# Kernel tuning notes

Hardware: AMD Instinct MI355X
Metric: run time of the kernel (lower is better)

The kernel has to match this reference:

```python
"""Two-layer interleaved hybrid decoder trunk.

Layer 0: pre-RMSNorm -> stick-breaking attention (strictly causal, no positional
         encoding) -> residual; pre-RMSNorm -> causal depthwise-conv gated MLP -> residual.
Layer 1: pre-RMSNorm -> DSA-style sparse attention (lightning indexer, top-k key
         gather, QK-norm + rotary, causal) -> residual; pre-RMSNorm -> conv gated MLP -> residual.

Input  x: (BATCH, SEQ, D_MODEL) float32
Output  : (BATCH, SEQ, D_MODEL)
"""
import math
import jax, jax.numpy as jnp
from jax import lax

D_MODEL = 2048
BATCH = 4
SEQ = 2048
DEPTH = 2

N_MIXERS = 2
N_HEADS = 16
HEAD_DIM = D_MODEL // N_HEADS
DSA_KV_HEADS = 4
DSA_GROUP = N_HEADS // DSA_KV_HEADS
IDX_HEADS = 16
IDX_DIM = 128
TOPK_MAX = 256
Q_BLOCK = 128
D_FF = 5632
CONV_WIDTH = 3
ROPE_THETA = 10000.0
NORM_EPS = 1e-6
N_A_LAYERS = (DEPTH + 1) // 2
N_B_LAYERS = DEPTH // 2

DSA_Q_COLS = N_HEADS * HEAD_DIM
DSA_KV_COLS = DSA_KV_HEADS * HEAD_DIM
DSA_QI_COLS = IDX_HEADS * IDX_DIM
DSA_KI_COLS = IDX_DIM
DSA_WI_COLS = IDX_HEADS
DSA_IN_COLS = DSA_Q_COLS + 2 * DSA_KV_COLS + DSA_QI_COLS + DSA_KI_COLS + DSA_WI_COLS


def _rmsnorm(x, g):
    xf = x.astype(jnp.float32)
    y = xf * lax.rsqrt(jnp.mean(xf * xf, axis=-1, keepdims=True) + NORM_EPS)
    return (y * g.astype(jnp.float32)).astype(x.dtype)


def _rope_tables(seq_len, dim):
    inv_freq = 1.0 / (ROPE_THETA ** (jnp.arange(0, dim, 2, dtype=jnp.float32) / dim))
    ang = jnp.arange(seq_len, dtype=jnp.float32)[:, None] * inv_freq[None, :]
    return jnp.cos(ang), jnp.sin(ang)


def _rope(x, cos, sin):
    half = x.shape[-1] // 2
    shp = (x.shape[1],) + (1,) * (x.ndim - 3) + (half,)
    c = cos.reshape(shp).astype(x.dtype)
    s = sin.reshape(shp).astype(x.dtype)
    x1, x2 = x[..., :half], x[..., half:]
    return jnp.concatenate([x1 * c - x2 * s, x2 * c + x1 * s], axis=-1)


def _stick_breaking_attention(h, w_qkv, w_o):
    B, S, _ = h.shape
    qkv = (h @ w_qkv).reshape(B, S, 3, N_HEADS, HEAD_DIM)
    q = qkv[:, :, 0].transpose(0, 2, 1, 3)
    k = qkv[:, :, 1].transpose(0, 2, 1, 3)
    v = qkv[:, :, 2].transpose(0, 2, 1, 3)
    nb = S // Q_BLOCK
    q_blocks = q.reshape(B, N_HEADS, nb, Q_BLOCK, HEAD_DIM).transpose(2, 0, 1, 3, 4)
    s_pos = jnp.arange(S)
    scale = 1.0 / math.sqrt(HEAD_DIM)

    def one_block(args):
        qb, bi = args
        t_pos = bi * Q_BLOCK + jnp.arange(Q_BLOCK)
        z = jnp.einsum('bhtd,bhsd->bhts', qb, k).astype(jnp.float32) * scale
        mask = (s_pos[None, :] < t_pos[:, None])[None, None]
        neg_log_1m_beta = jnp.where(mask, jax.nn.softplus(z), 0.0)
        between = lax.cumsum(neg_log_1m_beta, axis=3, reverse=True) - neg_log_1m_beta
        log_a = jax.nn.log_sigmoid(z) - between
        a = jnp.where(mask, jnp.exp(log_a), 0.0)
        return jnp.einsum('bhts,bhsd->bhtd', a.astype(v.dtype), v)

    out = lax.map(one_block, (q_blocks, jnp.arange(nb)))
    out = out.transpose(1, 0, 3, 2, 4).reshape(B, S, N_HEADS * HEAD_DIM)
    return out @ w_o


def _dsa_attention(h, w_in, q_norm_g, k_norm_g, ik_norm_g, w_o):
    B, S, _ = h.shape
    proj = h @ w_in
    o0 = DSA_Q_COLS
    o1 = o0 + DSA_KV_COLS
    o2 = o1 + DSA_KV_COLS
    o3 = o2 + DSA_QI_COLS
    o4 = o3 + DSA_KI_COLS
    q = proj[..., :o0].reshape(B, S, N_HEADS, HEAD_DIM)
    k = proj[..., o0:o1].reshape(B, S, DSA_KV_HEADS, HEAD_DIM)
    v = proj[..., o1:o2].reshape(B, S, DSA_KV_HEADS, HEAD_DIM)
    qi = proj[..., o2:o3].reshape(B, S, IDX_HEADS, IDX_DIM)
    ki = proj[..., o3:o4]
    wi = proj[..., o4:]

    cos, sin = _rope_tables(S, HEAD_DIM)
    q = _rope(_rmsnorm(q, q_norm_g), cos, sin)
    k = _rope(_rmsnorm(k, k_norm_g), cos, sin)
    cos_i, sin_i = _rope_tables(S, IDX_DIM)
    qi = _rope(qi, cos_i, sin_i)
    ki = _rope(_rmsnorm(ki, ik_norm_g), cos_i, sin_i)

    topk = min(TOPK_MAX, S // 4)
    nb = S // Q_BLOCK
    q_b = q.reshape(B, nb, Q_BLOCK, N_HEADS, HEAD_DIM).swapaxes(0, 1)
    qi_b = qi.reshape(B, nb, Q_BLOCK, IDX_HEADS, IDX_DIM).swapaxes(0, 1)
    wi_b = wi.reshape(B, nb, Q_BLOCK, IDX_HEADS).swapaxes(0, 1)
    s_pos = jnp.arange(S)
    b_idx = jnp.arange(B)[:, None, None]
    idx_scale = 1.0 / math.sqrt(IDX_DIM)
    head_w_scale = 1.0 / math.sqrt(IDX_HEADS)
    attn_scale = 1.0 / math.sqrt(HEAD_DIM)

    def one_block(args):
        qb, qib, wib, bi = args
        t_pos = bi * Q_BLOCK + jnp.arange(Q_BLOCK)
        logits = jnp.einsum('bthe,bse->bths', qib, ki).astype(jnp.float32) * idx_scale
        score = jnp.einsum('bths,bth->bts', jax.nn.relu(logits),
                           wib.astype(jnp.float32)) * head_w_scale
        admissible = (s_pos[None, :] <= t_pos[:, None])[None]
        score = jnp.where(admissible, score, -jnp.inf)
        _, sel = lax.top_k(score, topk)
        k_sel = k[b_idx, sel]
        v_sel = v[b_idx, sel]
        valid = sel <= t_pos[None, :, None]
        qg = qb.reshape(B, Q_BLOCK, DSA_KV_HEADS, DSA_GROUP, HEAD_DIM)
        s = jnp.einsum('btgrd,btkgd->btgrk', qg, k_sel).astype(jnp.float32) * attn_scale
        s = jnp.where(valid[:, :, None, None, :], s, -jnp.inf)
        p = jax.nn.softmax(s, axis=-1)
        o = jnp.einsum('btgrk,btkgd->btgrd', p.astype(v.dtype), v_sel)
        return o.reshape(B, Q_BLOCK, N_HEADS * HEAD_DIM)

    out = lax.map(one_block, (q_b, qi_b, wi_b, jnp.arange(nb)))
    out = out.swapaxes(0, 1).reshape(B, S, N_HEADS * HEAD_DIM)
    return out @ w_o


def _conv_ffn(h, w_up, conv_w, conv_b, w_down):
    u = h @ w_up
    S = u.shape[1]
    up = jnp.pad(u, ((0, 0), (CONV_WIDTH - 1, 0), (0, 0)))
    c = conv_b
    for j in range(CONV_WIDTH):
        c = c + up[:, j:j + S] * conv_w[j]
    gate, val = jnp.split(c, 2, axis=-1)
    return (jax.nn.silu(gate) * val) @ w_down


def setup_inputs(seed: int = 0) -> dict:
    key = jax.random.key(seed)
    ks = jax.random.split(key, 16)
    f32 = jnp.float32

    def nrm(k, shape, fan_in):
        return jax.random.normal(k, shape, f32) * (fan_in ** -0.5)

    def gain(k, shape):
        return 1.0 + 0.02 * jax.random.normal(k, shape, f32)

    return {
        "x": jax.random.normal(ks[0], (BATCH, SEQ, D_MODEL), f32),
        "attn_norm_g": gain(ks[1], (DEPTH, D_MODEL)),
        "ffn_norm_g": gain(ks[2], (DEPTH, D_MODEL)),
        "sb_w_qkv": nrm(ks[3], (N_A_LAYERS, D_MODEL, 3 * N_HEADS * HEAD_DIM), D_MODEL),
        "sb_w_o": nrm(ks[4], (N_A_LAYERS, N_HEADS * HEAD_DIM, D_MODEL), N_HEADS * HEAD_DIM),
        "dsa_w_in": nrm(ks[5], (N_B_LAYERS, D_MODEL, DSA_IN_COLS), D_MODEL),
        "dsa_q_norm_g": gain(ks[6], (N_B_LAYERS, HEAD_DIM)),
        "dsa_k_norm_g": gain(ks[7], (N_B_LAYERS, HEAD_DIM)),
        "dsa_ik_norm_g": gain(ks[8], (N_B_LAYERS, IDX_DIM)),
        "dsa_w_o": nrm(ks[9], (N_B_LAYERS, N_HEADS * HEAD_DIM, D_MODEL), N_HEADS * HEAD_DIM),
        "ffn_w_up": nrm(ks[10], (DEPTH, D_MODEL, 2 * D_FF), D_MODEL),
        "ffn_conv_w": nrm(ks[11], (DEPTH, CONV_WIDTH, 2 * D_FF), CONV_WIDTH),
        "ffn_conv_b": 0.01 * jax.random.normal(ks[12], (DEPTH, 2 * D_FF), f32),
        "ffn_w_down": nrm(ks[13], (DEPTH, D_FF, D_MODEL), D_FF),
    }


def reference(x, attn_norm_g, ffn_norm_g, sb_w_qkv, sb_w_o, dsa_w_in, dsa_q_norm_g,
              dsa_k_norm_g, dsa_ik_norm_g, dsa_w_o, ffn_w_up, ffn_conv_w, ffn_conv_b,
              ffn_w_down):
    for i in range(DEPTH):
        h = _rmsnorm(x, attn_norm_g[i])
        j = i // N_MIXERS
        if i % N_MIXERS == 0:
            mix = _stick_breaking_attention(h, sb_w_qkv[j], sb_w_o[j])
        else:
            mix = _dsa_attention(h, dsa_w_in[j], dsa_q_norm_g[j], dsa_k_norm_g[j],
                                 dsa_ik_norm_g[j], dsa_w_o[j])
        x = x + mix
        h = _rmsnorm(x, ffn_norm_g[i])
        x = x + _conv_ffn(h, ffn_w_up[i], ffn_conv_w[i], ffn_conv_b[i], ffn_w_down[i])
    return x
```

## Files before the change

kernel.hip:

```cpp
#include <hip/hip_runtime.h>
#include <hip/hip_cooperative_groups.h>
#include <cstdio>
#include <cstdint>
namespace cg = cooperative_groups;

#ifndef HOST_REP_PHASE
#define HOST_REP_PHASE -1
#endif
#ifndef HOST_REP_EXTRA
#define HOST_REP_EXTRA 0
#endif
#ifndef MK_ONE_LAUNCH
#define MK_ONE_LAUNCH 1
#endif

#define LAS __attribute__((address_space(3)))
typedef unsigned short bf16_t;
typedef short bf16x8 __attribute__((ext_vector_type(8)));
typedef short s16x4 __attribute__((ext_vector_type(4)));
typedef float f32x4 __attribute__((ext_vector_type(4)));
typedef float f32x2 __attribute__((ext_vector_type(2)));
typedef float f32x16 __attribute__((ext_vector_type(16)));
typedef unsigned u32x4 __attribute__((ext_vector_type(4)));
typedef unsigned u32x2 __attribute__((ext_vector_type(2)));
// ... 208 lines not shown
            PG8_BAR; PG8_WAIT_L(0); PG8_MMA(0, 1, At, B1); PG8_BAR;
            PG8_LDA(At, 1, 1); PG8_STAGE(PG8_SA(1, 0), a3, voffA);
            PG8_BAR; PG8_WAIT_L(0); PG8_MMA(1, 0, At, B0); PG8_BAR; PG8_SCHED;
            PG8_STAGE(PG8_SB(1, 1), b3 + hstep, voffB);
            PG8_WAIT_V(6); PG8_BAR; PG8_MMA(1, 1, At, B1); PG8_BAR;
            }
        }
        if constexpr (ALIGN_EPI) { if (wr == 0) PG8_BAR; }
        { int fr_ = fr, fq_ = fq; asm volatile("" : "+v"(fr_), "+v"(fq_)); E(acc, cur, wr, wc, fr_, fq_); }
        if (!has_next) break;
#pragma unroll
        for (int a = 0; a < 2; ++a)
#pragma unroll
            for (int b = 0; b < 2; ++b)
#pragma unroll
                for (int m = 0; m < 4; ++m)
#pragma unroll
                    for (int n = 0; n < 2; ++n) acc[a][b][m][n] = (f32x4){0.f, 0.f, 0.f, 0.f};
        cur = nxt; cA = nA; cB = nB; ++ui;
        if constexpr (ALIGN_EPI) { if (wr == 1) PG8_BAR; }
    }
    PG8_WAIT_V(0);
    if constexpr (!ALIGN_EPI) { if (wr == 0) PG8_BAR; }
    PG8_BAR;
#undef PG8_SA
#undef PG8_SB
#undef PG8_STAGE
#undef PG8_LDA
#undef PG8_LDB
#undef PG8_MMA
#undef PG8_WAIT_V
#undef PG8_WAIT_L
#undef PG8_BAR
#undef PG8_SCHED
}
}
using pg8::Unit;
typedef f32x4 AccT[2][2][4][2];

struct EpiQKV {
    static constexpr bool PERM = true;
    unsigned char* ws;
    __device__ __forceinline__ void operator()(const AccT& acc, const Unit& u, int wr, int wc, int fr, int fq) const {
        const int row0 = u.pm * 256 + wr * 64 + fr, kind = u.pn >> 3, colt = (u.pn & 7) * 256 + wc * 32 + 8 * fq;
        if (kind == 0) {
            bf16_t* base = (bf16_t*)(ws + WS_Q);
#pragma unroll
            for (int ai = 0; ai < 2; ++ai)
#pragma unroll
                for (int m = 0; m < 4; ++m) { bf16_t* rowp = base + (size_t)(row0 + ai * 128 + m * 16) * DM + colt;
#pragma unroll
                    for (int bj = 0; bj < 2; ++bj) { const f32x4 v0 = acc[ai][bj][m][0] * QSCALE, v1 = acc[ai][bj][m][1] * QSCALE;
                        u32x4 w; w.x = pk2(v0[0], v0[1]); w.y = pk2(v0[2], v0[3]); w.z = pk2(v1[0], v1[1]); w.w = pk2(v1[2], v1[3]);
                        *(u32x4*)(rowp + bj * 128) = w; } }
        } else if (kind == 1) {
            bf16_t* KF = (bf16_t*)(ws + WS_K);
#pragma unroll
            for (int ai = 0; ai < 2; ++ai)
#pragma unroll
                for (int m = 0; m < 4; ++m) { const int row = row0 + ai * 128 + m * 16, b = row >> 11, st = row & 2047;
#pragma unroll
                    for (int bj = 0; bj < 2; ++bj) { const int c0 = colt + bj * 128, h = c0 >> 7, d0 = c0 & 127;
                        const size_t idx = ((((size_t)(b * NH + h) * 64 + (st >> 5)) * 8 + (d0 >> 4)) * 64 + (st & 31) + 32 * ((d0 >> 3) & 1)) * 8;
                        const f32x4 v0 = acc[ai][bj][m][0], v1 = acc[ai][bj][m][1];
                        u32x4 w; w.x = pk2(v0[0], v0[1]); w.y = pk2(v0[2], v0[3]); w.z = pk2(v1[0], v1[1]); w.w = pk2(v1[2], v1[3]);
                        *(u32x4*)(KF + idx) = w; } }
        } else {
            bf16_t* VF = (bf16_t*)(ws + WS_VT);
#pragma unroll
            for (int ai = 0; ai < 2; ++ai)
#pragma unroll
                for (int m = 0; m < 4; ++m) { const int row = row0 + ai * 128 + m * 16, b = row >> 11, st = row & 2047, k32 = st & 31, kk = k32 & 15;
                    const int slot = 4 * (kk >> 3) + (kk & 3), lhi = 32 * ((kk >> 2) & 1), s2 = k32 >> 4;
#pragma unroll
                    for (int bj = 0; bj < 2; ++bj) { const int c0 = colt + bj * 128, h = c0 >> 7, d0 = c0 & 127;
                        bf16_t* p = VF + (((((size_t)(b * NH + h) * 64 + (st >> 5)) * 4 + (d0 >> 5)) * 2 + s2) * 64 + (d0 & 31) + lhi) * 8 + slot;
#pragma unroll
                        for (int n = 0; n < 2; ++n)
#pragma unroll
                            for (int j = 0; j < 4; ++j) p[(4 * n + j) * 8] = f2bf(acc[ai][bj][m][n][j]); } }
        }
    }
};
struct EpiRes {
    static constexpr bool PERM = true;
    const float* res; float* out; bf16_t* outb; float* part;
    __device__ __forceinline__ void operator()(const AccT& acc, const Unit& u, int wr, int wc, int fr, int fq) const {
        const int row0 = u.pm * 256 + wr * 64 + fr, col0 = u.pn * 256 + wc * 32 + 8 * fq;
        f32x4 rb[2][4];
#define ER_LOAD(buf, g) do { const size_t off_ = (size_t)(row0 + ((g) >> 2) * 128 + ((g) & 3) * 16) * DM + col0; \
            rb[buf][0] = *(const f32x4*)(res + off_); rb[buf][1] = *(const f32x4*)(res + off_ + 4); rb[buf][2] = *(const f32x4*)(res + off_ + 128); rb[buf][3] = *(const f32x4*)(res + off_ + 132); } while (0)
        ER_LOAD(0, 0);
#pragma unroll
        for (int g = 0; g < 8; ++g) {
            const int ai = g >> 2, m = g & 3, cur = g & 1;
            if (g + 1 < 8) ER_LOAD(cur ^ 1, g + 1);
            const int row = row0 + ai * 128 + m * 16; const size_t off = (size_t)row * DM + col0; float ss = 0.f;
#pragma unroll
            for (int bj = 0; bj < 2; ++bj) {
                const f32x4 v0 = acc[ai][bj][m][0] + rb[cur][2 * bj], v1 = acc[ai][bj][m][1] + rb[cur][2 * bj + 1];
                *(f32x4*)(out + off + bj * 128) = v0; *(f32x4*)(out + off + bj * 128 + 4) = v1;
                if (outb) { u32x4 w; w.x = pk2(v0[0], v0[1]); w.y = pk2(v0[2], v0[3]); w.z = pk2(v1[0], v1[1]); w.w = pk2(v1[2], v1[3]); *(u32x4*)(outb + off + bj * 128) = w; }
                ss += (v0[0] * v0[0] + v0[1] * v0[1]) + (v0[2] * v0[2] + v0[3] * v0[3]) + (v1[0] * v1[0] + v1[1] * v1[1]) + (v1[2] * v1[2] + v1[3] * v1[3]); }
            if (part) { ss += __shfl_xor(ss, 16); ss += __shfl_xor(ss, 32); if (fq == 0) part[(size_t)row * 32 + u.pn * 4 + wc] = ss; }
        }
#undef ER_LOAD
    }
};
struct EpiUp {
    static constexpr bool PERM = true;
    bf16_t* U; const float* part;
    __device__ __forceinline__ void operator()(const AccT& acc, const Unit& u, int wr, int wc, int fr, int fq) const {
        const int row0 = u.pm * 256 + wr * 64 + fr, col0 = u.pn * 256 + wc * 32 + 8 * fq;
#pragma unroll
        for (int ai = 0; ai < 2; ++ai)
#pragma unroll
            for (int m = 0; m < 4; ++m) { const int row = row0 + ai * 128 + m * 16; const float rs = row_rstd(part, row, fq); bf16_t* rowp = U + (size_t)row * NUP + col0;
#pragma unroll
                for (int bj = 0; bj < 2; ++bj) { const f32x4 v0 = acc[ai][bj][m][0] * rs, v1 = acc[ai][bj][m][1] * rs;
                    u32x4 w; w.x = pk2(v0[0], v0[1]); w.y = pk2(v0[2], v0[3]); w.z = pk2(v1[0], v1[1]); w.w = pk2(v1[2], v1[3]);
                    *(u32x4*)(rowp + bj * 128) = w; } }
    }
};
__device__ __forceinline__ float dpp_ror1(float v) { return __int_as_float(__builtin_amdgcn_update_dpp(0, __float_as_int(v), 0x121, 0xf, 0xf, false)); }
__device__ __forceinline__ float dpp_ror2(float v) { return __int_as_float(__builtin_amdgcn_update_dpp(0, __float_as_int(v), 0x122, 0xf, 0xf, false)); }
struct EpiUpConv {
    static constexpr bool PERM = true;
    bf16_t* ACT; const float* part; const float* cw; const float* cb; LAS float* hal;
    __device__ __forceinline__ void operator()(AccT& acc, const Unit& u, int wr, int wc, int fr, int fq) const {
        const int grow0 = 254 * u.pm - 2 + wr * 64 + fr;
#pragma unroll
        for (int ai = 0; ai < 2; ++ai)
#pragma unroll
            for (int m = 0; m < 4; ++m) { const int grow = grow0 + ai * 128 + m * 16; const int rowc = grow < 0 ? 0 : (grow >= MTOK ? MTOK - 1 : grow);
                const float rs = row_rstd(part, rowc, fq);
#pragma unroll
                for (int bj = 0; bj < 2; ++bj) { acc[ai][bj][m][0] *= rs; acc[ai][bj][m][1] *= rs; } }
        const int colw = wc * 32 + 8 * fq;
        if (fr >= 14) {
#pragma unroll
            for (int ai = 0; ai < 2; ++ai)
#pragma unroll
                for (int bj = 0; bj < 2; ++bj)
#pragma unroll
                    for (int n = 0; n < 2; ++n) *(LAS f32x4*)(hal + ((ai * 2 + wr) * 2 + (fr - 14)) * 256 + bj * 128 + colw + 4 * n) = acc[ai][bj][3][n];
        }
        asm volatile("s_waitcnt lgkmcnt(0)" ::: "memory"); __builtin_amdgcn_s_barrier(); asm volatile("" ::: "memory");
#pragma unroll
        for (int n = 0; n < 2; ++n) {
            const int ch = u.pn * 128 + colw + 4 * n;
            f32x4 w[2][3], bb[2];
#pragma unroll
            for (int bj = 0; bj < 2; ++bj) { bb[bj] = *(const f32x4*)(cb + bj * FF + ch);
#pragma unroll
                for (int t = 0; t < 3; ++t) w[bj][t] = *(const f32x4*)(cw + (size_t)t * NUP + bj * FF + ch); }
#pragma unroll
            for (int ai = 0; ai < 2; ++ai)
#pragma unroll
                for (int m = 0; m < 4; ++m) {
                    const int lrow = ai * 128 + wr * 64 + m * 16 + fr, grow = 254 * u.pm - 2 + lrow, pos = grow & 2047;
                    f32x4 cv[2];
#pragma unroll
                    for (int bj = 0; bj < 2; ++bj) {
                        const f32x4 cur = acc[ai][bj][m][n];
                        f32x4 q1, q2;
                        if (m > 0) { const f32x4 pv = acc[ai][bj][m - 1][n];
#pragma unroll
                            for (int e = 0; e < 4; ++e) { q1[e] = dpp_ror1(pv[e]); q2[e] = dpp_ror2(pv[e]); } }
                        else { const int slab = ai * 2 + wr - 1; f32x4 h1 = (f32x4){0.f, 0.f, 0.f, 0.f}, h2 = h1;
                            if (slab >= 0) { h1 = *(const LAS f32x4*)(hal + (slab * 2 + 1) * 256 + bj * 128 + colw + 4 * n); h2 = *(const LAS f32x4*)(hal + (slab * 2) * 256 + bj * 128 + colw + 4 * n); }
                            q1 = h1; q2 = (fr == 1) ? h1 : h2; }
                        f32x4 c = bb[bj];
#pragma unroll
                        for (int e = 0; e < 4; ++e) { const float r1 = dpp_ror1(cur[e]), r2 = dpp_ror2(cur[e]);
                            const float p1 = fr >= 1 ? r1 : q1[e], p2 = fr >= 2 ? r2 : q2[e];
                            float v = c[e] + w[bj][2][e] * cur[e];
                            if (pos >= 1) v += w[bj][1][e] * p1;
                            if (pos >= 2) v += w[bj][0][e] * p2;
                            c[e] = v; }
                        cv[bj] = c;
                    }
                    float a4[4];
#pragma unroll
                    for (int e = 0; e < 4; ++e) { const float gx = cv[0][e]; a4[e] = gx * __builtin_amdgcn_rcpf(1.0f + __expf(-gx)) * cv[1][e]; }
                    if (lrow >= 2 && grow < MTOK) { u32x2 o; o.x = pk2(a4[0], a4[1]); o.y = pk2(a4[2], a4[3]); *(u32x2*)(ACT + (size_t)grow * FF + ch) = o; }
// ... 44 lines not shown
                if (wc == 0) {
#pragma unroll
                    for (int ai = 0; ai < 2; ++ai)
#pragma unroll
                        for (int m = 0; m < 4; ++m) { const int row = row0 + ai * 128 + m * 16; *(f32x4*)(WI + (size_t)row * 16 + 4 * fq) = acc_in[ai][bj][m][0] * rs[ai][m]; } }
            } else {
                const bool norm = (hh < 20) || (hh == 40);
                const float* g = (const float*)(ws + WS_GAIN) + (hh < 16 ? 0 : (hh < 20 ? 128 : 256));
                f32x4 g0 = (f32x4){1.f, 1.f, 1.f, 1.f}, g1 = g0;
                if (norm) { g0 = *(const f32x4*)(g + dl); g1 = *(const f32x4*)(g + dl + 64); }
                size_t boff; int ld, cb;
                if (hh < 16) { boff = WS_Q; ld = DM; cb = hh * HD; } else if (hh < 20) { boff = WS_KD; ld = KVH * HD; cb = (hh - 16) * HD; }
                else if (hh < 40) { boff = WS_QI; ld = DM; cb = (hh - 24) * HD; } else { boff = WS_KI; ld = HD; cb = 0; }
                bf16_t* base = (bf16_t*)(ws + boff);
                const float osc = hh < 16 ? QSCALE : 1.0f;
#pragma unroll
                for (int ai = 0; ai < 2; ++ai)
#pragma unroll
                    for (int m = 0; m < 4; ++m) { const int lrow = ai * 128 + wr * 64 + m * 16 + fr, row = u.pm * 256 + lrow, pos = row & 2047;
                        float sc = rs[ai][m];
                        if (norm) { const f32x4 t = *(const LAS f32x4*)(scr + lrow * 8 + bj * 4); sc *= 1.0f / sqrtf(((t[0] + t[1]) + (t[2] + t[3])) * (1.0f / HD) + NORM_EPS); }
                        sc *= osc;
                        const f32x4 c = *(const f32x4*)(ropeC + pos * 64 + dl), sn = *(const f32x4*)(ropeS + pos * 64 + dl);
                        const f32x4 y0 = acc_in[ai][bj][m][0] * g0 * sc, y1 = acc_in[ai][bj][m][1] * g1 * sc;
                        const f32x4 o0 = y0 * c - y1 * sn, o1 = y1 * c + y0 * sn;
                        bf16_t* rp = base + (size_t)row * ld + cb + dl;
                        u32x2 w0, w1; w0.x = pk2(o0[0], o0[1]); w0.y = pk2(o0[2], o0[3]); w1.x = pk2(o1[0], o1[1]); w1.y = pk2(o1[2], o1[3]);
                        *(u32x2*)rp = w0; *(u32x2*)(rp + 64) = w1; }
            }
        }
    }
};

enum { WM_PLAIN = 0, WM_UP = 1, WM_IN = 2 };
__device__ __forceinline__ int colmap(int kind, int np) {
    if (kind == WM_UP) { const int pn = np >> 8, bj = (np >> 7) & 1, q = np & 127; return bj * FF + 128 * pn + q; }
    if (kind == WM_IN) { const int hh = np >> 7, p = np & 127, d = 16 * (p >> 5) + (p & 15) + 64 * ((p >> 4) & 1);
        if (hh < 41) return hh * 128 + d; return (p < 16) ? (5248 + p) : -1; }
    return np;
}
struct WJ { const float* W; const float* gain; bf16_t* WT; int K, N, NP, kind, local; };
__device__ __forceinline__ void tr_load(const WJ& j, int lane, f32x4 (&v)[16]) {
    const int nblk = j.NP / 64, kb = j.local / nblk, nb = j.local - kb * nblk, k0 = 64 * kb, n0 = 64 * nb;
    const int src = colmap(j.kind, n0 + 4 * (lane & 15)), rg = lane >> 4;
    const float* p = j.W + (size_t)(k0 + rg) * j.N + (src >= 0 ? src : 0);
#pragma unroll
    for (int i = 0; i < 16; ++i) { v[i] = *(const f32x4*)(p + (size_t)(4 * i) * j.N); if (src < 0) v[i] = (f32x4){0.f, 0.f, 0.f, 0.f}; }
}
__device__ __forceinline__ void tr_process(const WJ& j, int lane, const f32x4 (&v)[16], LAS float* scr) {
    const int nblk = j.NP / 64, kb = j.local / nblk, nb = j.local - kb * nblk, k0 = 64 * kb, n0 = 64 * nb;
    const int rg = lane >> 4, cg = lane & 15;
    float gl = 1.0f; if (j.gain) gl = j.gain[k0 + lane];
#pragma unroll
    for (int i = 0; i < 16; ++i) { const int kk = 4 * i + rg; const float g = __shfl(gl, kk); LAS float* d = scr + kk * 65 + 4 * cg;
        d[0] = v[i][0] * g; d[1] = v[i][1] * g; d[2] = v[i][2] * g; d[3] = v[i][3] * g; }
    asm volatile("s_waitcnt lgkmcnt(0)" ::: "memory");
    const int c = lane & 7;
#pragma unroll
    for (int jj = 0; jj < 8; ++jj) { const int n = (lane >> 3) + 8 * jj; const LAS float* s = scr + (8 * c) * 65 + n;
        u32x4 o; o.x = pk2(s[0 * 65], s[1 * 65]); o.y = pk2(s[2 * 65], s[3 * 65]); o.z = pk2(s[4 * 65], s[5 * 65]); o.w = pk2(s[6 * 65], s[7 * 65]);
        *(u32x4*)(j.WT + (size_t)(n0 + n) * j.K + k0 + 8 * c) = o; }
    asm volatile("s_waitcnt lgkmcnt(0)" ::: "memory");
}

struct Args {
    const float* x; const float* attn_g; const float* ffn_g; const float* w_qkv; const float* w_o0; const float* w_in;
    const float* qn_g; const float* kn_g; const float* ikn_g; const float* w_o1; const float* w_up; const float* conv_w; const float* conv_b; const float* w_down;
    float* out; unsigned char* ws; int ph_lo, ph_hi;
};

constexpr int WI0 = 32 * 96, WI1 = WI0 + 32 * 32, WI2 = WI1 + 32 * 84, WI3 = WI2 + 32 * 32, WI4 = WI3 + 32 * 176, WI5 = WI4 + 32 * 176, WI6 = WI5 + 88 * 32, WI7 = WI6 + 88 * 32;
__device__ __forceinline__ WJ wj_decode(const Args& a, int it) {
    unsigned char* ws = a.ws; WJ j;
    if (it < WI0)      j = WJ{a.w_qkv, nullptr, (bf16_t*)(ws + WS_WQKV), DM, NQKV, NQKV, WM_PLAIN, it};
    else if (it < WI1) j = WJ{a.w_o0, nullptr, (bf16_t*)(ws + WS_WO0), DM, DM, DM, WM_PLAIN, it - WI0};
    else if (it < WI2) j = WJ{a.w_in, a.attn_g + DM, (bf16_t*)(ws + WS_WIN), DM, NIN, NINP, WM_IN, it - WI1};
    else if (it < WI3) j = WJ{a.w_o1, nullptr, (bf16_t*)(ws + WS_WO1), DM, DM, DM, WM_PLAIN, it - WI2};
    else if (it < WI4) j = WJ{a.w_up, a.ffn_g, (bf16_t*)(ws + WS_WUP), DM, NUP, NUP, WM_UP, it - WI3};
    else if (it < WI5) j = WJ{a.w_up + (size_t)DM * NUP, a.ffn_g + DM, (bf16_t*)(ws + WS_WUP + 44 * MiB), DM, NUP, NUP, WM_UP, it - WI4};
    else if (it < WI6) j = WJ{a.w_down, nullptr, (bf16_t*)(ws + WS_WDN), FF, DM, DM, WM_PLAIN, it - WI5};
    else               j = WJ{a.w_down + (size_t)FF * DM, nullptr, (bf16_t*)(ws + WS_WDN + 22 * MiB), FF, DM, DM, WM_PLAIN, it - WI6};
    return j;
}
__device__ __forceinline__ void convert_items(const Args& a, LAS float* scr, int lo, int hi, int vw, int nvw, int lane) {
    int it = lo + vw;
    if (it >= hi) return;
    f32x4 va[16], vb[16];
    WJ ja = wj_decode(a, it), jb = ja;
    tr_load(ja, lane, va);
    for (;;) {
        int nx = it + nvw; bool hn = nx < hi;
        if (hn) { jb = wj_decode(a, nx); tr_load(jb, lane, vb); }
        tr_process(ja, lane, va, scr);
        if (!hn) break;
        it = nx; nx = it + nvw; hn = nx < hi;
        if (hn) { ja = wj_decode(a, nx); tr_load(ja, lane, va); }
        tr_process(jb, lane, vb, scr);
        if (!hn) break;
        it = nx;
    }
}
struct Offload { int g_up, g_in; bool up0, in1, up1; };
__device__ __forceinline__ Offload make_offload(int G) {
    Offload o; const int u_up = 33 * (NUP / 256), u_in = (MTOK / 256) * (NINP / 256);
    const int r_up = (u_up + G - 1) / G, r_in = (u_in + G - 1) / G;
    o.g_up = (u_up + r_up - 1) / r_up; o.g_in = (u_in + r_in - 1) / r_in;
    o.up0 = (G - o.g_up) >= 8; o.up1 = o.up0; o.in1 = (G - o.g_in) >= 16;
    return o;
}
__device__ __forceinline__ void prologue_phase(const Args& a, LAS unsigned char* lds, int gw, int ngw, int wave, int lane, const Offload& offl) {
    unsigned char* ws = a.ws;
    LAS float* scr = (LAS float*)(lds + wave * 16640);
    convert_items(a, scr, 0, WI1, gw, ngw, lane);
    convert_items(a, scr, WI3, WI4, gw, ngw, lane);
    if (!offl.up0) { convert_items(a, scr, WI5, WI6, gw, ngw, lane); convert_items(a, scr, WI1, WI2, gw, ngw, lane); }
    if (!offl.in1) { convert_items(a, scr, WI2, WI3, gw, ngw, lane); convert_items(a, scr, WI4, WI5, gw, ngw, lane); }
    if (!offl.up1) { convert_items(a, scr, WI6, WI7, gw, ngw, lane); }
    bf16_t* XB = (bf16_t*)(ws + WS_XB);
    for (int m = gw; m < MTOK; m += ngw) {
        const f32x4* xr = (const f32x4*)(a.x + (size_t)m * DM) + lane;
        f32x4 v[8]; float s = 0.f;
#pragma unroll
        for (int j = 0; j < 8; ++j) { v[j] = xr[64 * j]; s += (v[j].x * v[j].x + v[j].y * v[j].y) + (v[j].z * v[j].z + v[j].w * v[j].w); }
        const float rstd = 1.0f / sqrtf(wave_sum(s) * (1.0f / DM) + NORM_EPS);
        u32x2* o8 = (u32x2*)(XB + (size_t)m * DM) + lane;
#pragma unroll
        for (int j = 0; j < 8; ++j) { const f32x4 g = ((const f32x4*)a.attn_g)[lane + 64 * j]; u32x2 w; w.x = pk2(v[j].x * rstd * g.x, v[j].y * rstd * g.y); w.y = pk2(v[j].z * rstd * g.z, v[j].w * rstd * g.w); o8[64 * j] = w; }
    }
    if (gw == 0) { float* gn = (float*)(ws + WS_GAIN); for (int i = lane; i < 128; i += 64) { gn[i] = a.qn_g[i]; gn[128 + i] = a.kn_g[i]; gn[256 + i] = a.ikn_g[i]; } }
    float* rc = (float*)(ws + WS_ROPE); float* rsn = rc + SEQ * 64;
    for (int i = gw * 64 + lane; i < SEQ * 64; i += ngw * 64) {
        const int pos = i >> 6, fi = i & 63;
        const float inv_freq = (float)(1.0 / exp2((double)fi * (2.0 / 128.0) * 13.287712379549449));
        const float ang = (float)pos * inv_freq;
        const double x = (double)ang; const double kq = rint(x * 0.63661977236758134308);
        double r = __builtin_fma(-kq, 1.57079632679489655800e+00, x); r = __builtin_fma(-kq, 6.12323399573676603587e-17, r);
        const double r2 = r * r;
        double sp = -1.0 / 6227020800.0; sp = sp * r2 + 1.0 / 39916800.0; sp = sp * r2 - 1.0 / 362880.0; sp = sp * r2 + 1.0 / 5040.0; sp = sp * r2 - 1.0 / 120.0; sp = sp * r2 + 1.0 / 6.0; const double sv = r - r * r2 * sp;
        double cp = 1.0 / 87178291200.0; cp = cp * r2 - 1.0 / 479001600.0; cp = cp * r2 + 1.0 / 3628800.0; cp = cp * r2 - 1.0 / 40320.0; cp = cp * r2 + 1.0 / 720.0; cp = cp * r2 - 1.0 / 24.0; cp = cp * r2 + 0.5; const double cv = 1.0 - r2 * cp;
        const int q = ((int)kq) & 3;
        const double cs = (q == 0) ? cv : (q == 1) ? -sv : (q == 2) ? -cv : sv;
        const double sn = (q == 0) ? sv : (q == 1) ? cv : (q == 2) ? -sv : -cv;
        rc[i] = (float)cs; rsn[i] = (float)sn;
    }
}

constexpr float SB_EXIT = 220.0f;
__device__ __forceinline__ void sb_attn_phase(const bf16_t* __restrict__ Q, const bf16_t* __restrict__ K, const bf16_t* __restrict__ Vt, bf16_t* __restrict__ O, int gw, int ngw, int lane) {
    const int r = lane & 31, hh = lane >> 5;
    bf16x8 uf[2];
#pragma unroll
    for (int s2 = 0; s2 < 2; ++s2) { u32x4 w;
        unsigned e[8];
#pragma unroll
        for (int j = 0; j < 8; ++j) { const int key = 16 * s2 + 8 * (j >> 2) + 4 * hh + (j & 3); e[j] = (key >= r) ? 0x3f80u : 0u; }
        w.x = e[0] | (e[1] << 16); w.y = e[2] | (e[3] << 16); w.z = e[4] | (e[5] << 16); w.w = e[6] | (e[7] << 16); uf[s2] = __builtin_bit_cast(bf16x8, w); }
    for (int unit = gw; unit < BATCH * NH * 64; unit += ngw) {
        const int bh = unit >> 6, qt = 63 - (unit & 63), b = bh >> 4, h = bh & 15, q0 = qt * 32;
        const bf16_t* qp = Q + (size_t)(b * SEQ + q0 + r) * DM + h * HD + 8 * hh;
        bf16x8 qf[8];
#pragma unroll
        for (int s = 0; s < 8; ++s) qf[s] = *(const bf16x8*)(qp + 16 * s);
        f32x16 o[4];
#pragma unroll
        for (int d = 0; d < 4; ++d) o[d] = f32x16{};
        float carry = 0.f;
        const bf16_t* kbase = K + (size_t)(b * SEQ + r) * DM + h * HD + 8 * hh;
        const bf16_t* vbase = Vt + ((size_t)bh * HD + r) * SEQ + 4 * hh;
        for (int kt = qt; kt >= 0; --kt) {
            const int key0 = kt * 32;
            const bf16_t* kp = kbase + (size_t)key0 * DM;
            bf16x8 kf[8];
#pragma unroll
            for (int s = 0; s < 8; ++s) kf[s] = *(const bf16x8*)(kp + 16 * s);
            bf16x8 vf[4][2];
#pragma unroll
            for (int d = 0; d < 4; ++d)
#pragma unroll
                for (int s2 = 0; s2 < 2; ++s2) { const bf16_t* vp = vbase + (size_t)(32 * d) * SEQ + key0 + 16 * s2;
                    const s16x4 lo = *(const s16x4*)vp, hi = *(const s16x4*)(vp + 8);
                    vf[d][s2] = (bf16x8){lo[0], lo[1], lo[2], lo[3], hi[0], hi[1], hi[2], hi[3]}; }
            f32x16 p = f32x16{};
#pragma unroll
            for (int s = 0; s < 8; ++s) p = __builtin_amdgcn_mfma_f32_32x32x16_bf16(kf[s], qf[s], p, 0, 0, 0);
            const bool diag = (kt == qt);
            f32x16 sp;
#pragma unroll
            for (int i = 0; i < 16; ++i) { const float z = p[i]; float v = fmaxf(z, 0.f) + __builtin_amdgcn_logf(1.0f + __builtin_amdgcn_exp2f(-fabsf(z)));
                if (diag && crow(i, hh) >= r) v = 0.f; sp[i] = v; }
            f32x16 c;
#pragma unroll
            for (int i = 0; i < 16; ++i) c[i] = carry;
            c = __builtin_amdgcn_mfma_f32_32x32x16_bf16(uf[0], pack8(sp, 0), c, 0, 0, 0);
            c = __builtin_amdgcn_mfma_f32_32x32x16_bf16(uf[1], pack8(sp, 8), c, 0, 0, 0);
            f32x16 av;
#pragma unroll
            for (int i = 0; i < 16; ++i) { float v = __builtin_amdgcn_exp2f(p[i] - c[i]); if (diag && crow(i, hh) >= r) v = 0.f; av[i] = v; }
            carry = swap_max(c[0]);
            const bf16x8 pa0 = pack8(av, 0), pa1 = pack8(av, 8);
#pragma unroll
// ... 472 lines not shown

__device__ __forceinline__ void sb_attn_waves(const bf16_t* __restrict__ Q, const bf16_t* __restrict__ KF, const bf16_t* __restrict__ VF, bf16_t* __restrict__ O, int gw, int ngw, int lane) {
    const int r = lane & 31, hh = lane >> 5, rm = r - 4 * hh;
    bf16x8 uf[2];
#pragma unroll
    for (int s2 = 0; s2 < 2; ++s2) { u32x4 w; unsigned e[8];
#pragma unroll
        for (int j = 0; j < 8; ++j) { const int key = 16 * s2 + 8 * (j >> 2) + 4 * hh + (j & 3); e[j] = (key >= r) ? 0x3f80u : 0u; }
        w.x = e[0] | (e[1] << 16); w.y = e[2] | (e[3] << 16); w.z = e[4] | (e[5] << 16); w.w = e[6] | (e[7] << 16); uf[s2] = __builtin_bit_cast(bf16x8, w); }
    for (int unit = gw; unit < BATCH * NH * 64; unit += ngw) {
        const int bh = unit >> 6, qt = 63 - (unit & 63), b = bh >> 4, h = bh & 15, q0 = qt * 32;
        const bf16_t* qp = Q + (size_t)(b * SEQ + q0 + r) * DM + h * HD + 8 * hh;
        bf16x8 qf[8];
#pragma unroll
        for (int s = 0; s < 8; ++s) qf[s] = *(const bf16x8*)(qp + 16 * s);
        f32x16 o[4];
#pragma unroll
        for (int d = 0; d < 4; ++d) o[d] = f32x16{};
        float carry = 0.f;
        const bf16x8* kbase = (const bf16x8*)KF + (size_t)bh * 64 * 8 * 64 + lane;
        const bf16x8* vbase = (const bf16x8*)VF + (size_t)bh * 64 * 8 * 64 + lane;
        bf16x8 kf[8];
#pragma unroll
        for (int s = 0; s < 8; ++s) kf[s] = kbase[(size_t)(qt * 8 + s) * 64];
        for (int kt = qt; kt >= 0; --kt) {
            bf16x8 vf[8], kn[8];
#pragma unroll
            for (int i = 0; i < 8; ++i) vf[i] = vbase[(size_t)(kt * 8 + i) * 64];
            const int ktn = kt > 0 ? kt - 1 : 0;
#pragma unroll
            for (int s = 0; s < 8; ++s) kn[s] = kbase[(size_t)(ktn * 8 + s) * 64];
            f32x16 p = f32x16{};
#pragma unroll
            for (int s = 0; s < 8; ++s) p = __builtin_amdgcn_mfma_f32_32x32x16_bf16(kf[s], qf[s], p, 0, 0, 0);
            f32x16 sp;
#pragma unroll
            for (int i = 0; i < 16; ++i) sp[i] = __builtin_amdgcn_logf(1.0f + __builtin_amdgcn_exp2f(fminf(p[i], 120.0f)));
            if (kt == qt) {
#pragma unroll
                for (int i = 0; i < 16; ++i) if (crow(i, 0) >= rm) { sp[i] = 0.f; p[i] = -1e30f; } }
            f32x16 c;
#pragma unroll
            for (int i = 0; i < 16; ++i) c[i] = carry;
            c = __builtin_amdgcn_mfma_f32_32x32x16_bf16(uf[0], pack8(sp, 0), c, 0, 0, 0);
            c = __builtin_amdgcn_mfma_f32_32x32x16_bf16(uf[1], pack8(sp, 8), c, 0, 0, 0);
#pragma unroll
            for (int i = 0; i < 16; ++i) p[i] = __builtin_amdgcn_exp2f(p[i] - c[i]);
            carry = swap_max(c[0]);
            const bf16x8 pa0 = pack8(p, 0), pa1 = pack8(p, 8);
#pragma unroll
            for (int d = 0; d < 4; ++d) { o[d] = __builtin_amdgcn_mfma_f32_32x32x16_bf16(vf[2 * d], pa0, o[d], 0, 0, 0); o[d] = __builtin_amdgcn_mfma_f32_32x32x16_bf16(vf[2 * d + 1], pa1, o[d], 0, 0, 0); }
            if (__all(carry > SB_EXIT)) break;
#pragma unroll
            for (int s = 0; s < 8; ++s) kf[s] = kn[s];
        }
        bf16_t* op = O + (size_t)(b * SEQ + q0 + r) * DM + h * HD + 4 * hh;
#pragma unroll
        for (int d = 0; d < 4; ++d)
#pragma unroll
            for (int g = 0; g < 4; ++g) { u32x2 w; w.x = pk2(o[d][4 * g], o[d][4 * g + 1]); w.y = pk2(o[d][4 * g + 2], o[d][4 * g + 3]); *(u32x2*)(op + 32 * d + 8 * g) = w; }
    }
}

constexpr int N_PHASES = 12;
__global__ void __launch_bounds__(512, 2) fwd_kernel(Args a) {
    extern __shared__ __attribute__((aligned(16))) unsigned char lds_raw[];
    LAS unsigned char* lds = (LAS unsigned char*)lds_raw;
    cg::grid_group grid = cg::this_grid();
    const int tid = threadIdx.x, lane = tid & 63, wave = __builtin_amdgcn_readfirstlane(tid >> 6);
    const int G = gridDim.x, bx = blockIdx.x;
    const int gw = bx * 8 + wave, ngw = G * 8;
    unsigned char* ws = a.ws;
    const int lo = a.ph_lo, hi = a.ph_hi;
#ifndef REP_PHASE
#define REP_PHASE -1
#endif
#ifndef REP_COUNT
#define REP_COUNT 1
#endif
#define IN(k) (lo <= (k) && (k) < hi)
#define GSYNC(k) do { if ((k) == 0 && a.ph_hi > 1000) grid.sync(); xcd_barrier(xbar); } while (0)
#define SEAM(k) do { if (IN(k) && IN((k) + 1)) GSYNC(k); } while (0)
#define REPS(k) for (int rep_ = 0; rep_ < ((k) == REP_PHASE ? REP_COUNT : 1); ++rep_, (void)(((k) == REP_PHASE && rep_ < REP_COUNT) ? (xcd_barrier(xbar), 0) : 0))
    bf16_t* XB = (bf16_t*)(ws + WS_XB); float* X1 = (float*)(ws + WS_X1); float* X2 = (float*)(ws + WS_X2); float* PART = (float*)(ws + WS_PART);
    bf16_t* Qb = (bf16_t*)(ws + WS_Q); bf16_t* Kb = (bf16_t*)(ws + WS_K); bf16_t* Vtb = (bf16_t*)(ws + WS_VT); bf16_t* Ob = (bf16_t*)(ws + WS_O);
    bf16_t* QIb = (bf16_t*)(ws + WS_QI); bf16_t* KDb = (bf16_t*)(ws + WS_KD); bf16_t* VTDb = (bf16_t*)(ws + WS_VTD); bf16_t* KIb = (bf16_t*)(ws + WS_KI);
    float* WIb = (float*)(ws + WS_WI); unsigned* MASKb = (unsigned*)(ws + WS_MASK);
    bf16_t* ACTb = (bf16_t*)(ws + WS_ACT);
    const float* ropeC = (const float*)(ws + WS_ROPE); const float* ropeS = ropeC + SEQ * 64;

    if (tid < 16) ((volatile LAS unsigned*)(lds + LDS_MISC))[tid] = 0u;
    __syncthreads();
    XcdBarrier xbar = xcd_barrier_post((unsigned*)(ws + WS_CTL), (volatile LAS unsigned*)(lds + LDS_MISC) + 8);
    const Offload offl = make_offload(G);
    if (IN(0)) REPS(0) { prologue_phase(a, lds, gw, ngw, wave, lane, offl); }
    SEAM(0);
    if (IN(1)) REPS(1) {
        pg8::Gemm g{XB, (const bf16_t*)(ws + WS_WQKV), MTOK, NQKV, DM}; pg8::StaticOrder S; S.init(MTOK, NQKV, G, bx);
        EpiQKV E{ws};
        pg8::gemm_phase<EpiQKV, pg8::StaticOrder, true, true>(lds, g, S, E);
    }
    SEAM(1);
    if (IN(2)) REPS(2) { sb_attn_waves(Qb, Kb, Vtb, Ob, gw, ngw, lane); }
    SEAM(2);
    if (IN(3)) REPS(3) {
        pg8::Gemm g{Ob, (const bf16_t*)(ws + WS_WO0), MTOK, DM, DM}; pg8::StaticOrder S; S.init(MTOK, DM, G, bx);
        EpiRes E{a.x, X1, XB, PART};
        pg8::gemm_phase<EpiRes, pg8::StaticOrder, true, true>(lds, g, S, E);
    }
    SEAM(3);
    if (IN(4)) REPS(4) {
        const int Gg = offl.up0 ? offl.g_up : G;
        if (bx < Gg) {
        pg8::Gemm g{XB, (const bf16_t*)(ws + WS_WUP), MTOK, NUP, DM, 254, -2}; pg8::StaticOrder S; S.init_tiles(33, NUP / 256, Gg, bx);
        EpiUpConv E{ACTb, PART, a.conv_w, a.conv_b, (LAS float*)(lds + LDS_EPI)};
        pg8::gemm_phase<EpiUpConv, pg8::StaticOrder, true, true>(lds, g, S, E);
        } else { LAS float* scr = (LAS float*)(lds + wave * 16640); const int vw = (bx - Gg) * 8 + wave, nvw = (G - Gg) * 8;
            convert_items(a, scr, WI5, WI6, vw, nvw, lane); convert_items(a, scr, WI1, WI2, vw, nvw, lane); }
    }
    SEAM(4);
    if (IN(5)) REPS(5) {
        pg8::Gemm g{ACTb, (const bf16_t*)(ws + WS_WDN), MTOK, DM, FF}; pg8::StaticOrder S; S.init(MTOK, DM, G, bx);
        EpiRes E{X1, X2, XB, PART};
        pg8::gemm_phase<EpiRes, pg8::StaticOrder, true, true>(lds, g, S, E);
    }
    SEAM(5);
    if (IN(6)) REPS(6) {
        const int Gg = offl.in1 ? offl.g_in : G;
        if (bx < Gg) {
        pg8::Gemm g{XB, (const bf16_t*)(ws + WS_WIN), MTOK, NINP, DM}; pg8::StaticOrder S; S.init(MTOK, NINP, Gg, bx);
        EpiDsaIn E{ws, (LAS float*)(lds + LDS_EPI)};
        pg8::gemm_phase<EpiDsaIn, pg8::StaticOrder, true, true>(lds, g, S, E);
        } else { LAS float* scr = (LAS float*)(lds + wave * 16640); const int vw = (bx - Gg) * 8 + wave, nvw = (G - Gg) * 8;
            convert_items(a, scr, WI2, WI3, vw, nvw, lane); convert_items(a, scr, WI4, WI5, vw, nvw, lane); }
    }
    SEAM(6);
    if (IN(7)) REPS(7) {
        for (int pr = bx; pr < 256; pr += G) { const int b = pr >> 6, p = pr & 63;
            for (int half = 0; half < 2; ++half) indexer_block(QIb, KIb, WIb, MASKb, (float*)(ws + WS_ACT), lds, b, half ? p : 127 - p, wave, lane, tid); }
    }
    SEAM(7);
    if (IN(8)) REPS(8) {
        for (int pr = bx; pr < 256; pr += G) { const int b = pr >> 6, g = (pr >> 4) & 3, p = pr & 15;
            for (int half = 0; half < 2; ++half) dsa_attn_block(Qb, KDb, VTDb, MASKb, Ob, lds, b, g, half ? p : 31 - p, wave, lane, tid); }
    }
    SEAM(8);
    if (IN(9)) REPS(9) {
        pg8::Gemm g{Ob, (const bf16_t*)(ws + WS_WO1), MTOK, DM, DM}; pg8::StaticOrder S; S.init(MTOK, DM, G, bx);
        EpiRes E{X2, X1, XB, PART};
        pg8::gemm_phase<EpiRes, pg8::StaticOrder, true, true>(lds, g, S, E);
    }
    SEAM(9);
    if (IN(10)) REPS(10) {
        const int Gg = offl.up1 ? offl.g_up : G;
        if (bx < Gg) {
        pg8::Gemm g{XB, (const bf16_t*)(ws + WS_WUP + 44 * MiB), MTOK, NUP, DM, 254, -2}; pg8::StaticOrder S; S.init_tiles(33, NUP / 256, Gg, bx);
        EpiUpConv E{ACTb, PART, a.conv_w + 3 * NUP, a.conv_b + NUP, (LAS float*)(lds + LDS_EPI)};
        pg8::gemm_phase<EpiUpConv, pg8::StaticOrder, true, true>(lds, g, S, E);
        } else { LAS float* scr = (LAS float*)(lds + wave * 16640); const int vw = (bx - Gg) * 8 + wave, nvw = (G - Gg) * 8;
            convert_items(a, scr, WI6, WI7, vw, nvw, lane); }
    }
    SEAM(10);
    if (IN(11)) REPS(11) {
        pg8::Gemm g{ACTb, (const bf16_t*)(ws + WS_WDN + 22 * MiB), MTOK, DM, FF}; pg8::StaticOrder S; S.init(MTOK, DM, G, bx);
        EpiRes E{X1, a.out, nullptr, nullptr};
        pg8::gemm_phase<EpiRes, pg8::StaticOrder, true, true>(lds, g, S, E);
    }
#undef IN
#undef SEAM
}

extern "C" void kernel_launch(void* const* d_in, const int* in_sizes, int n_in, void* d_out, int out_size, void* d_ws, size_t ws_size, hipStream_t stream) {
    static int grid = 0;
    if (grid == 0) {
        if (n_in != 14 || out_size != MTOK * DM || ws_size < WS_END) { fprintf(stderr, "kernel_launch: unexpected shapes (n_in %d out %d ws %zu)\n", n_in, out_size, ws_size); grid = -1; return; }
        int dev = 0, cus = 0, per_cu = 0;
        hipGetDevice(&dev); hipDeviceGetAttribute(&cus, hipDeviceAttributeMultiprocessorCount, dev);
        if (hipFuncSetAttribute((const void*)fwd_kernel, hipFuncAttributeMaxDynamicSharedMemorySize, LDS_BYTES) != hipSuccess) { fprintf(stderr, "kernel_launch: hipFuncSetAttribute failed\n"); grid = -1; return; }
        if (hipOccupancyMaxActiveBlocksPerMultiprocessor(&per_cu, (const void*)fwd_kernel, 512, LDS_BYTES) != hipSuccess || per_cu < 1) { fprintf(stderr, "kernel_launch: occupancy query says %d\n", per_cu); per_cu = 1; }
        (void)hipGetLastError();
        grid = cus;
    }
    if (grid < 0) return;
    Args a{};
    a.x = (const float*)d_in[0]; a.attn_g = (const float*)d_in[1]; a.ffn_g = (const float*)d_in[2]; a.w_qkv = (const float*)d_in[3]; a.w_o0 = (const float*)d_in[4]; a.w_in = (const float*)d_in[5];
    a.qn_g = (const float*)d_in[6]; a.kn_g = (const float*)d_in[7]; a.ikn_g = (const float*)d_in[8]; a.w_o1 = (const float*)d_in[9]; a.w_up = (const float*)d_in[10]; a.conv_w = (const float*)d_in[11];
    a.conv_b = (const float*)d_in[12]; a.w_down = (const float*)d_in[13]; a.out = (float*)d_out; a.ws = (unsigned char*)d_ws;
    if (hipMemsetAsync((char*)d_ws + WS_CTL, 0, CTL_BYTES, stream) != hipSuccess) { fprintf(stderr, "kernel_launch: hipMemsetAsync failed\n"); return; }
#if MK_ONE_LAUNCH
    a.ph_lo = 0; a.ph_hi = N_PHASES;
    void* args[] = {&a};
    hipError_t e = hipLaunchCooperativeKernel((const void*)fwd_kernel, dim3(grid), dim3(512), args, LDS_BYTES, stream);
    if (e != hipSuccess) fprintf(stderr, "cooperative launch failed: %s (grid %d)\n", hipGetErrorString(e), grid);
#else
    for (int pp = 0; pp < N_PHASES + HOST_REP_EXTRA; ++pp) {
        const int p = pp < N_PHASES ? pp : -1;
        if (p < 0) continue;
        for (int hr = 0; hr < ((p == HOST_REP_PHASE) ? 1 + HOST_REP_EXTRA : 1); ++hr) {
        a.ph_lo = p; a.ph_hi = p + 1;
        void* args[] = {&a};
        hipError_t e = hipLaunchCooperativeKernel((const void*)fwd_kernel, dim3(grid), dim3(512), args, LDS_BYTES, stream);
        if (e != hipSuccess) { fprintf(stderr, "launch %d failed: %s (grid %d)\n", p, hipGetErrorString(e), grid); break; }
        }
    }
#endif
}
```

Measured before the change: 1.959 ms.

## Keep residual stream in bf16 and overlap weight conversion with stick-breaking attention

The residual epilogue becomes a template that can read and write bf16, so the fp32 X1/X2 residual buffers are dropped and the residual lives only in the bf16 XB buffer, with fp32 output kept for the final layer. This cuts epilogue memory traffic but rounds the residual stream to bf16 between sublayers, which loses accuracy. Weight conversion for w_o0, w_in and w_up is moved out of the prologue into the stick-breaking attention phase: half the waves run attention while the other half convert, then they swap. convert_items now takes two index ranges so two conversion lists are walked in one loop.

```diff
diff --git a/kernel.hip b/kernel.hip
--- a/kernel.hip
+++ b/kernel.hip
@@ -314,14 +314,16 @@
         }
     }
 };
+template <bool RES_F32, bool OUT_F32>
 struct EpiRes {
     static constexpr bool PERM = true;
-    const float* res; float* out; bf16_t* outb; float* part;
+    const void* res; void* out; float* part;
     __device__ __forceinline__ void operator()(const AccT& acc, const Unit& u, int wr, int wc, int fr, int fq) const {
         const int row0 = u.pm * 256 + wr * 64 + fr, col0 = u.pn * 256 + wc * 32 + 8 * fq;
-        f32x4 rb[2][4];
+        f32x4 rf[2][4]; u32x4 rh[2][2];
 #define ER_LOAD(buf, g) do { const size_t off_ = (size_t)(row0 + ((g) >> 2) * 128 + ((g) & 3) * 16) * DM + col0; \
-            rb[buf][0] = *(const f32x4*)(res + off_); rb[buf][1] = *(const f32x4*)(res + off_ + 4); rb[buf][2] = *(const f32x4*)(res + off_ + 128); rb[buf][3] = *(const f32x4*)(res + off_ + 132); } while (0)
+            if (RES_F32) { const float* r_ = (const float*)res; rf[buf][0] = *(const f32x4*)(r_ + off_); rf[buf][1] = *(const f32x4*)(r_ + off_ + 4); rf[buf][2] = *(const f32x4*)(r_ + off_ + 128); rf[buf][3] = *(const f32x4*)(r_ + off_ + 132); } \
+            else { const bf16_t* r_ = (const bf16_t*)res; rh[buf][0] = *(const u32x4*)(r_ + off_); rh[buf][1] = *(const u32x4*)(r_ + off_ + 128); } } while (0)
         ER_LOAD(0, 0);
 #pragma unroll
         for (int g = 0; g < 8; ++g) {
@@ -330,9 +332,14 @@
             const int row = row0 + ai * 128 + m * 16; const size_t off = (size_t)row * DM + col0; float ss = 0.f;
 #pragma unroll
             for (int bj = 0; bj < 2; ++bj) {
-                const f32x4 v0 = acc[ai][bj][m][0] + rb[cur][2 * bj], v1 = acc[ai][bj][m][1] + rb[cur][2 * bj + 1];
-                *(f32x4*)(out + off + bj * 128) = v0; *(f32x4*)(out + off + bj * 128 + 4) = v1;
-                if (outb) { u32x4 w; w.x = pk2(v0[0], v0[1]); w.y = pk2(v0[2], v0[3]); w.z = pk2(v1[0], v1[1]); w.w = pk2(v1[2], v1[3]); *(u32x4*)(outb + off + bj * 128) = w; }
+                f32x4 r0, r1;
+                if (RES_F32) { r0 = rf[cur][2 * bj]; r1 = rf[cur][2 * bj + 1]; }
+                else { const u32x4 h = rh[cur][bj];
+                    r0 = (f32x4){__uint_as_float(h.x << 16), __uint_as_float(h.x & 0xffff0000u), __uint_as_float(h.y << 16), __uint_as_float(h.y & 0xffff0000u)};
+                    r1 = (f32x4){__uint_as_float(h.z << 16), __uint_as_float(h.z & 0xffff0000u), __uint_as_float(h.w << 16), __uint_as_float(h.w & 0xffff0000u)}; }
+                const f32x4 v0 = acc[ai][bj][m][0] + r0, v1 = acc[ai][bj][m][1] + r1;
+                if (OUT_F32) { float* o_ = (float*)out; *(f32x4*)(o_ + off + bj * 128) = v0; *(f32x4*)(o_ + off + bj * 128 + 4) = v1; }
+                else { bf16_t* o_ = (bf16_t*)out; u32x4 w; w.x = pk2(v0[0], v0[1]); w.y = pk2(v0[2], v0[3]); w.z = pk2(v1[0], v1[1]); w.w = pk2(v1[2], v1[3]); *(u32x4*)(o_ + off + bj * 128) = w; }
                 ss += (v0[0] * v0[0] + v0[1] * v0[1]) + (v0[2] * v0[2] + v0[3] * v0[3]) + (v1[0] * v1[0] + v1[1] * v1[1]) + (v1[2] * v1[2] + v1[3] * v1[3]); }
             if (part) { ss += __shfl_xor(ss, 16); ss += __shfl_xor(ss, 32); if (fq == 0) part[(size_t)row * 32 + u.pn * 4 + wc] = ss; }
         }
@@ -543,23 +550,27 @@
     else               j = WJ{a.w_down + (size_t)FF * DM, nullptr, (bf16_t*)(ws + WS_WDN + 22 * MiB), FF, DM, DM, WM_PLAIN, it - WI6};
     return j;
 }
-__device__ __forceinline__ void convert_items(const Args& a, LAS float* scr, int lo, int hi, int vw, int nvw, int lane) {
-    int it = lo + vw;
+__device__ __forceinline__ void convert_items(const Args& a, LAS float* scr, int lo1, int hi1, int lo2, int hi2, int vw, int nvw, int lane) {
+    const int n1 = hi1 - lo1, hi = n1 + (hi2 - lo2);
+#define CV_ITEM(v) wj_decode(a, (v) < n1 ? lo1 + (v) : lo2 + ((v) - n1))
+    int it = vw;
     if (it >= hi) return;
     f32x4 va[16], vb[16];
-    WJ ja = wj_decode(a, it), jb = ja;
+    WJ ja = CV_ITEM(it), jb = ja;
     tr_load(ja, lane, va);
+#pragma nounroll
     for (;;) {
         int nx = it + nvw; bool hn = nx < hi;
-        if (hn) { jb = wj_decode(a, nx); tr_load(jb, lane, vb); }
+        if (hn) { jb = CV_ITEM(nx); tr_load(jb, lane, vb); }
         tr_process(ja, lane, va, scr);
         if (!hn) break;
         it = nx; nx = it + nvw; hn = nx < hi;
-        if (hn) { ja = wj_decode(a, nx); tr_load(ja, lane, va); }
+        if (hn) { ja = CV_ITEM(nx); tr_load(ja, lane, va); }
         tr_process(jb, lane, vb, scr);
         if (!hn) break;
         it = nx;
     }
+#undef CV_ITEM
 }
 struct Offload { int g_up, g_in; bool up0, in1, up1; };
 __device__ __forceinline__ Offload make_offload(int G) {
@@ -572,11 +583,12 @@
 __device__ __forceinline__ void prologue_phase(const Args& a, LAS unsigned char* lds, int gw, int ngw, int wave, int lane, const Offload& offl) {
     unsigned char* ws = a.ws;
     LAS float* scr = (LAS float*)(lds + wave * 16640);
-    convert_items(a, scr, 0, WI1, gw, ngw, lane);
-    convert_items(a, scr, WI3, WI4, gw, ngw, lane);
-    if (!offl.up0) { convert_items(a, scr, WI5, WI6, gw, ngw, lane); convert_items(a, scr, WI1, WI2, gw, ngw, lane); }
-    if (!offl.in1) { convert_items(a, scr, WI2, WI3, gw, ngw, lane); convert_items(a, scr, WI4, WI5, gw, ngw, lane); }
-    if (!offl.up1) { convert_items(a, scr, WI6, WI7, gw, ngw, lane); }
+    convert_items(a, scr, 0, WI0, 0, 0, gw, ngw, lane);
+    if (!offl.up0 || !offl.in1 || !offl.up1) {
+        if (!offl.up0) convert_items(a, scr, WI5, WI6, WI2, WI3, gw, ngw, lane);
+        if (!offl.in1) convert_items(a, scr, WI4, WI5, 0, 0, gw, ngw, lane);
+        if (!offl.up1) convert_items(a, scr, WI6, WI7, 0, 0, gw, ngw, lane);
+    }
     bf16_t* XB = (bf16_t*)(ws + WS_XB);
     for (int m = gw; m < MTOK; m += ngw) {
         const f32x4* xr = (const f32x4*)(a.x + (size_t)m * DM) + lane;
@@ -1215,7 +1227,7 @@
 #define GSYNC(k) do { if ((k) == 0 && a.ph_hi > 1000) grid.sync(); xcd_barrier(xbar); } while (0)
 #define SEAM(k) do { if (IN(k) && IN((k) + 1)) GSYNC(k); } while (0)
 #define REPS(k) for (int rep_ = 0; rep_ < ((k) == REP_PHASE ? REP_COUNT : 1); ++rep_, (void)(((k) == REP_PHASE && rep_ < REP_COUNT) ? (xcd_barrier(xbar), 0) : 0))
-    bf16_t* XB = (bf16_t*)(ws + WS_XB); float* X1 = (float*)(ws + WS_X1); float* X2 = (float*)(ws + WS_X2); float* PART = (float*)(ws + WS_PART);
+    bf16_t* XB = (bf16_t*)(ws + WS_XB); float* PART = (float*)(ws + WS_PART);
     bf16_t* Qb = (bf16_t*)(ws + WS_Q); bf16_t* Kb = (bf16_t*)(ws + WS_K); bf16_t* Vtb = (bf16_t*)(ws + WS_VT); bf16_t* Ob = (bf16_t*)(ws + WS_O);
     bf16_t* QIb = (bf16_t*)(ws + WS_QI); bf16_t* KDb = (bf16_t*)(ws + WS_KD); bf16_t* VTDb = (bf16_t*)(ws + WS_VTD); bf16_t* KIb = (bf16_t*)(ws + WS_KI);
     float* WIb = (float*)(ws + WS_WI); unsigned* MASKb = (unsigned*)(ws + WS_MASK);
@@ -1234,12 +1246,19 @@
         pg8::gemm_phase<EpiQKV, pg8::StaticOrder, true, true>(lds, g, S, E);
     }
     SEAM(1);
-    if (IN(2)) REPS(2) { sb_attn_waves(Qb, Kb, Vtb, Ob, gw, ngw, lane); }
+    if (IN(2)) REPS(2) {
+        LAS float* scr = (LAS float*)(lds + wave * 16640);
+#pragma nounroll
+        for (int step = 0; step < 2; ++step) {
+            if ((step == 0) == (wave < 4)) sb_attn_waves(Qb, Kb, Vtb, Ob, gw, ngw, lane);
+            else { convert_items(a, scr, WI0, WI1, WI3, WI4, gw, ngw, lane); convert_items(a, scr, WI1, WI2, 0, 0, gw, ngw, lane); }
+        }
+    }
     SEAM(2);
     if (IN(3)) REPS(3) {
         pg8::Gemm g{Ob, (const bf16_t*)(ws + WS_WO0), MTOK, DM, DM}; pg8::StaticOrder S; S.init(MTOK, DM, G, bx);
-        EpiRes E{a.x, X1, XB, PART};
-        pg8::gemm_phase<EpiRes, pg8::StaticOrder, true, true>(lds, g, S, E);
+        EpiRes<true, false> E{a.x, XB, PART};
+        pg8::gemm_phase<EpiRes<true, false>, pg8::StaticOrder, true, true>(lds, g, S, E);
     }
     SEAM(3);
     if (IN(4)) REPS(4) {
@@ -1249,13 +1268,13 @@
         EpiUpConv E{ACTb, PART, a.conv_w, a.conv_b, (LAS float*)(lds + LDS_EPI)};
         pg8::gemm_phase<EpiUpConv, pg8::StaticOrder, true, true>(lds, g, S, E);
         } else { LAS float* scr = (LAS float*)(lds + wave * 16640); const int vw = (bx - Gg) * 8 + wave, nvw = (G - Gg) * 8;
-            convert_items(a, scr, WI5, WI6, vw, nvw, lane); convert_items(a, scr, WI1, WI2, vw, nvw, lane); }
+            convert_items(a, scr, WI5, WI6, WI2, WI3, vw, nvw, lane); }
     }
     SEAM(4);
     if (IN(5)) REPS(5) {
         pg8::Gemm g{ACTb, (const bf16_t*)(ws + WS_WDN), MTOK, DM, FF}; pg8::StaticOrder S; S.init(MTOK, DM, G, bx);
-        EpiRes E{X1, X2, XB, PART};
-        pg8::gemm_phase<EpiRes, pg8::StaticOrder, true, true>(lds, g, S, E);
+        EpiRes<false, false> E{XB, XB, PART};
+        pg8::gemm_phase<EpiRes<false, false>, pg8::StaticOrder, true, true>(lds, g, S, E);
     }
     SEAM(5);
     if (IN(6)) REPS(6) {
@@ -1265,7 +1284,7 @@
         EpiDsaIn E{ws, (LAS float*)(lds + LDS_EPI)};
         pg8::gemm_phase<EpiDsaIn, pg8::StaticOrder, true, true>(lds, g, S, E);
         } else { LAS float* scr = (LAS float*)(lds + wave * 16640); const int vw = (bx - Gg) * 8 + wave, nvw = (G - Gg) * 8;
-            convert_items(a, scr, WI2, WI3, vw, nvw, lane); convert_items(a, scr, WI4, WI5, vw, nvw, lane); }
+            convert_items(a, scr, WI4, WI5, 0, 0, vw, nvw, lane); }
     }
     SEAM(6);
     if (IN(7)) REPS(7) {
@@ -1280,8 +1299,8 @@
     SEAM(8);
     if (IN(9)) REPS(9) {
         pg8::Gemm g{Ob, (const bf16_t*)(ws + WS_WO1), MTOK, DM, DM}; pg8::StaticOrder S; S.init(MTOK, DM, G, bx);
-        EpiRes E{X2, X1, XB, PART};
-        pg8::gemm_phase<EpiRes, pg8::StaticOrder, true, true>(lds, g, S, E);
+        EpiRes<false, false> E{XB, XB, PART};
+        pg8::gemm_phase<EpiRes<false, false>, pg8::StaticOrder, true, true>(lds, g, S, E);
     }
     SEAM(9);
     if (IN(10)) REPS(10) {
@@ -1291,13 +1310,13 @@
         EpiUpConv E{ACTb, PART, a.conv_w + 3 * NUP, a.conv_b + NUP, (LAS float*)(lds + LDS_EPI)};
         pg8::gemm_phase<EpiUpConv, pg8::StaticOrder, true, true>(lds, g, S, E);
         } else { LAS float* scr = (LAS float*)(lds + wave * 16640); const int vw = (bx - Gg) * 8 + wave, nvw = (G - Gg) * 8;
-            convert_items(a, scr, WI6, WI7, vw, nvw, lane); }
+            convert_items(a, scr, WI6, WI7, 0, 0, vw, nvw, lane); }
     }
     SEAM(10);
     if (IN(11)) REPS(11) {
         pg8::Gemm g{ACTb, (const bf16_t*)(ws + WS_WDN + 22 * MiB), MTOK, DM, FF}; pg8::StaticOrder S; S.init(MTOK, DM, G, bx);
-        EpiRes E{X1, a.out, nullptr, nullptr};
-        pg8::gemm_phase<EpiRes, pg8::StaticOrder, true, true>(lds, g, S, E);
+        EpiRes<false, true> E{XB, a.out, nullptr};
+        pg8::gemm_phase<EpiRes<false, true>, pg8::StaticOrder, true, true>(lds, g, S, E);
     }
 #undef IN
 #undef SEAM
```

Result: faster. 1.901 ms (-2.9%).
